# Kernel tuning notes

Hardware: AMD Instinct MI355X
Metric: run time of the kernel (lower is better)

Reference implementation:

```python
import jax
import jax.numpy as jnp
from jax import lax
import numpy as np

D_MODEL = 1024
BATCH = 2
SEQ = 8192
DEPTH = 1

MEM_LEN = 256
ROPE_THETA = 500000.0
LN_EPS = 1e-5
ALPHA = (2.0 * DEPTH) ** 0.25
BETA = (8.0 * DEPTH) ** -0.25
GMLP_WIDTH = D_MODEL
GMLP_GROUPS = 8
GMLP_CHUNK = 128
NSA_HEADS = 16
NSA_HEAD_DIM = D_MODEL // NSA_HEADS
NSA_KV_HEADS = 4
NSA_GROUP = NSA_HEADS // NSA_KV_HEADS
NSA_KV_DIM = NSA_KV_HEADS * NSA_HEAD_DIM
ROT_DIM = NSA_HEAD_DIM // 4
CMP_BLOCK = 32
CMP_STRIDE = 16
CMP_HIDDEN = 4 * NSA_HEAD_DIM
SLC_BLOCK = 64
N_SELECT = 16
WINDOW = 512
Q_BLOCK = 128
XATTN_HEADS = 4
XATTN_HEAD_DIM = D_MODEL // XATTN_HEADS
D_FF = 4 * D_MODEL
IN_SIZES = (GMLP_WIDTH, GMLP_WIDTH, NSA_HEADS * NSA_HEAD_DIM, 6 * NSA_KV_DIM, 3 * NSA_HEADS, D_MODEL, D_MODEL)
IN_COLS = sum(IN_SIZES)


def layer_norm(x, g, b):
    xf = x.astype(jnp.float32)
    mu = jnp.mean(xf, axis=-1, keepdims=True)
    var = jnp.mean(jnp.square(xf - mu), axis=-1, keepdims=True)
    y = (xf - mu) * lax.rsqrt(var + LN_EPS) * g.astype(jnp.float32) + b.astype(jnp.float32)
    return y.astype(x.dtype)


def masked_softmax(s, mask):
    s = jnp.where(mask, s.astype(jnp.float32), -1e30)
    p = jax.nn.softmax(s, axis=-1)
    return jnp.where(mask, p, 0.0)


def partial_rope(x, pos):
    half = ROT_DIM // 2
    inv = ROPE_THETA ** (-jnp.arange(half, dtype=jnp.float32) / half)
    ang = pos.astype(jnp.float32)[..., None] * inv
    cos = jnp.cos(ang)[:, :, None, :]
    sin = jnp.sin(ang)[:, :, None, :]
    xf = x.astype(jnp.float32)
    x1, x2, rest = xf[..., :half], xf[..., half:ROT_DIM], xf[..., ROT_DIM:]
    out = jnp.concatenate([x1 * cos - x2 * sin, x2 * cos + x1 * sin, rest], axis=-1)
    return out.astype(x.dtype)


def gmlp_spatial_gating(u, v, ln_g, ln_b, w_s, b_s):
    B, S, C = v.shape
    v = layer_norm(v, ln_g, ln_b)
    vg = v.reshape(B, S // GMLP_CHUNK, GMLP_CHUNK, GMLP_GROUPS, C // GMLP_GROUPS)
    w = jnp.tril(w_s)
    mixed = jnp.einsum('gts,bnsgc->bntgc', w, vg) + b_s.T[None, None, :, :, None]
    return u * mixed.reshape(B, S, C)


def compress_blocks(k, pe, w1, b1, w2, b2):
    B, S = k.shape[:2]
    n_cmp = (S - CMP_BLOCK) // CMP_STRIDE + 1
    idx = CMP_STRIDE * np.arange(n_cmp)[:, None] + np.arange(CMP_BLOCK)[None, :]
    blocks = k[:, idx] + pe[None, None, :, None, :]
    flat = blocks.transpose(0, 1, 3, 2, 4).reshape(B, n_cmp, NSA_KV_HEADS, CMP_BLOCK * NSA_HEAD_DIM)
    h = jax.nn.gelu(flat @ w1 + b1)
    return h @ w2 + b2


def nsa_attention(q, k_cmp, v_cmp, k_slc, v_slc, k_win, v_win, g_nsa, positions,
                  cmp_k_pe, cmp_k_w1, cmp_k_b1, cmp_k_w2, cmp_k_b2,
                  cmp_v_pe, cmp_v_w1, cmp_v_b1, cmp_v_w2, cmp_v_b2):
    B, S = q.shape[:2]
    dt = q.dtype
    n_cmp = (S - CMP_BLOCK) // CMP_STRIDE + 1
    n_slc = S // SLC_BLOCK
    n_sel = min(N_SELECT, n_slc)
    n_qb = S // Q_BLOCK
    scale = NSA_HEAD_DIM ** -0.5

    q = partial_rope(q, positions).reshape(B, S, NSA_KV_HEADS, NSA_GROUP, NSA_HEAD_DIM)
    k_slc = partial_rope(k_slc, positions)
    k_win = partial_rope(k_win, positions)
    cmp_start = CMP_STRIDE * np.arange(n_cmp)
    cmp_end = cmp_start + CMP_BLOCK - 1
    kc = partial_rope(compress_blocks(k_cmp, cmp_k_pe, cmp_k_w1, cmp_k_b1, cmp_k_w2, cmp_k_b2), positions[:, cmp_end])
    vc = compress_blocks(v_cmp, cmp_v_pe, cmp_v_w1, cmp_v_b1, cmp_v_w2, cmp_v_b2)

    slc_start = SLC_BLOCK * np.arange(n_slc)
    overlap = jnp.asarray(((cmp_start[:, None] <= slc_start[None, :] + SLC_BLOCK - 1)
                           & (cmp_end[:, None] >= slc_start[None, :])).astype(np.float32))

    ks_blocks = k_slc.reshape(B, n_slc, SLC_BLOCK, NSA_KV_HEADS, NSA_HEAD_DIM).transpose(0, 3, 1, 2, 4)
    vs_blocks = v_slc.reshape(B, n_slc, SLC_BLOCK, NSA_KV_HEADS, NSA_HEAD_DIM).transpose(0, 3, 1, 2, 4)
    pad = ((0, 0), (WINDOW, 0), (0, 0), (0, 0))
    kw_pad = jnp.pad(k_win, pad)
    vw_pad = jnp.pad(v_win, pad)
    gates = jax.nn.sigmoid(g_nsa.astype(jnp.float32)).astype(dt).reshape(B, S, NSA_KV_HEADS, NSA_GROUP, 3)
    b_ix = jnp.arange(B)[:, None, None, None]
    h_ix = jnp.arange(NSA_KV_HEADS)[None, :, None, None]
    cmp_end_j = jnp.asarray(cmp_end)
    blk = jnp.arange(n_slc)
    m_sel = n_sel * SLC_BLOCK

    def query_block(qb):
        q0 = qb * Q_BLOCK
        t = q0 + jnp.arange(Q_BLOCK)
        qblk = lax.dynamic_slice_in_dim(q, q0, Q_BLOCK, axis=1)
        gblk = lax.dynamic_slice_in_dim(gates, q0, Q_BLOCK, axis=1)
        s_c = jnp.einsum('bqhgd,bnhd->bhgqn', qblk, kc) * scale
        p_c = masked_softmax(s_c, cmp_end_j[None, :] <= t[:, None])
        o_c = jnp.einsum('bhgqn,bnhd->bqhgd', p_c.astype(dt), vc)
        p_slc = jnp.einsum('bhgqn,nj->bhqj', p_c, overlap)
        cur = t // SLC_BLOCK
        valid = blk[None, :] <= cur[:, None]
        forced = (blk[None, :] == 0) | (blk[None, :] == cur[:, None]) | (blk[None, :] == cur[:, None] - 1)
        score = jnp.where(forced, jnp.inf, jnp.where(valid, p_slc, -jnp.inf))
        _, sel = lax.top_k(score, n_sel)
        k_sel = ks_blocks[b_ix, h_ix, sel].reshape(B, NSA_KV_HEADS, Q_BLOCK, m_sel, NSA_HEAD_DIM)
        v_sel = vs_blocks[b_ix, h_ix, sel].reshape(B, NSA_KV_HEADS, Q_BLOCK, m_sel, NSA_HEAD_DIM)
        kpos = (sel[..., None] * SLC_BLOCK + jnp.arange(SLC_BLOCK)).reshape(B, NSA_KV_HEADS, 1, Q_BLOCK, m_sel)
        s_s = jnp.einsum('bqhgd,bhqmd->bhgqm', qblk, k_sel) * scale
        p_s = masked_softmax(s_s, kpos <= t[:, None])
        o_s = jnp.einsum('bhgqm,bhqmd->bqhgd', p_s.astype(dt), v_sel)
        kw = lax.dynamic_slice_in_dim(kw_pad, q0, Q_BLOCK + WINDOW, axis=1)
        vw = lax.dynamic_slice_in_dim(vw_pad, q0, Q_BLOCK + WINDOW, axis=1)
        kpos_w = q0 - WINDOW + jnp.arange(Q_BLOCK + WINDOW)
        diff = t[:, None] - kpos_w[None, :]
        mask_w = (diff >= 0) & (diff < WINDOW) & (kpos_w[None, :] >= 0)
        s_w = jnp.einsum('bqhgd,bkhd->bhgqk', qblk, kw) * scale
        p_w = masked_softmax(s_w, mask_w)
        o_w = jnp.einsum('bhgqk,bkhd->bqhgd', p_w.astype(dt), vw)
        return gblk[..., 0:1] * o_c + gblk[..., 1:2] * o_s + gblk[..., 2:3] * o_w

    o = lax.map(query_block, jnp.arange(n_qb))
    return o.transpose(1, 0, 2, 3, 4, 5).reshape(B, S, NSA_HEADS * NSA_HEAD_DIM)


def memory_cross_attention(h, mem, w_q, w_kv, w_o):
    B, S, _ = h.shape
    M = mem.shape[1]
    q = (h @ w_q).reshape(B, S, XATTN_HEADS, XATTN_HEAD_DIM)
    k, v = jnp.split(mem @ w_kv, 2, axis=-1)
    k = k.reshape(B, M, XATTN_HEADS, XATTN_HEAD_DIM)
    v = v.reshape(B, M, XATTN_HEADS, XATTN_HEAD_DIM)
    s = jnp.einsum('bshd,bmhd->bhsm', q, k).astype(jnp.float32) * (XATTN_HEAD_DIM ** -0.5)
    p = jax.nn.softmax(s, axis=-1).astype(h.dtype)
    o = jnp.einsum('bhsm,bmhd->bshd', p, v).reshape(B, S, D_MODEL)
    return o @ w_o


def setup_inputs(seed: int = 0) -> dict:
    key = jax.random.key(seed)
    ks = iter(jax.random.split(key, 48))
    L = DEPTH

    def nrm(shape, scale):
        return scale * jax.random.normal(next(ks), shape, jnp.float32)

    def gain(shape):
        return 1.0 + nrm(shape, 0.02)

    fl = CMP_BLOCK * NSA_HEAD_DIM
    return {
        'x': nrm((BATCH, SEQ, D_MODEL), 1.0),
        'mem': nrm((BATCH, MEM_LEN, D_MODEL), 1.0),
        'positions': jnp.broadcast_to(jnp.arange(SEQ, dtype=jnp.int32), (BATCH, SEQ)),
        'ln_in_g': gain((D_MODEL,)),
        'ln_in_b': nrm((D_MODEL,), 0.02),
        'w_in': nrm((L, D_MODEL, IN_COLS), D_MODEL ** -0.5),
        'gmlp_ln_g': gain((L, GMLP_WIDTH)),
        'gmlp_ln_b': nrm((L, GMLP_WIDTH), 0.02),
        'gmlp_ws': nrm((L, GMLP_GROUPS, GMLP_CHUNK, GMLP_CHUNK), GMLP_CHUNK ** -0.5),
        'gmlp_bs': gain((L, GMLP_GROUPS, GMLP_CHUNK)),
        'cmp_k_pe': nrm((L, CMP_BLOCK, NSA_HEAD_DIM), 0.02),
        'cmp_k_w1': nrm((L, fl, CMP_HIDDEN), fl ** -0.5),
        'cmp_k_b1': nrm((L, CMP_HIDDEN), 0.02),
        'cmp_k_w2': nrm((L, CMP_HIDDEN, NSA_HEAD_DIM), CMP_HIDDEN ** -0.5),
        'cmp_k_b2': nrm((L, NSA_HEAD_DIM), 0.02),
        'cmp_v_pe': nrm((L, CMP_BLOCK, NSA_HEAD_DIM), 0.02),
        'cmp_v_w1': nrm((L, fl, CMP_HIDDEN), fl ** -0.5),
        'cmp_v_b1': nrm((L, CMP_HIDDEN), 0.02),
        'cmp_v_w2': nrm((L, CMP_HIDDEN, NSA_HEAD_DIM), CMP_HIDDEN ** -0.5),
        'cmp_v_b2': nrm((L, NSA_HEAD_DIM), 0.02),
        'w_out': nrm((L, D_MODEL, D_MODEL), BETA * D_MODEL ** -0.5),
        'ln1_g': gain((L, D_MODEL)),
        'ln1_b': nrm((L, D_MODEL), 0.02),
        'w_xq': nrm((L, D_MODEL, D_MODEL), D_MODEL ** -0.5),
        'w_xkv': nrm((L, D_MODEL, 2 * D_MODEL), D_MODEL ** -0.5),
        'w_xo': nrm((L, D_MODEL, D_MODEL), BETA * D_MODEL ** -0.5),
        'ln2_g': gain((L, D_MODEL)),
        'ln2_b': nrm((L, D_MODEL), 0.02),
        'w_ff1': nrm((L, D_MODEL, D_FF), D_MODEL ** -0.5),
        'w_ff2': nrm((L, D_FF, D_MODEL), BETA * D_FF ** -0.5),
        'ln3_g': gain((L, D_MODEL)),
        'ln3_b': nrm((L, D_MODEL), 0.02),
    }


def reference(x, mem, positions, ln_in_g, ln_in_b, w_in, gmlp_ln_g, gmlp_ln_b, gmlp_ws, gmlp_bs,
              cmp_k_pe, cmp_k_w1, cmp_k_b1, cmp_k_w2, cmp_k_b2,
              cmp_v_pe, cmp_v_w1, cmp_v_b1, cmp_v_w2, cmp_v_b2,
              w_out, ln1_g, ln1_b, w_xq, w_xkv, w_xo, ln2_g, ln2_b, w_ff1, w_ff2, ln3_g, ln3_b):
    B, S, _ = x.shape
    split_idx = [int(c) for c in np.cumsum(IN_SIZES)[:-1]]
    h = layer_norm(x, ln_in_g, ln_in_b)
    for l in range(DEPTH):
        z = h @ w_in[l]
        u, v, q, kv, g_nsa, g_a, g_b = jnp.split(z, split_idx, axis=-1)
        y_a = gmlp_spatial_gating(jax.nn.gelu(u), jax.nn.gelu(v), gmlp_ln_g[l], gmlp_ln_b[l], gmlp_ws[l], gmlp_bs[l])
        k_cmp, v_cmp, k_slc, v_slc, k_win, v_win = [
            t.reshape(B, S, NSA_KV_HEADS, NSA_HEAD_DIM) for t in jnp.split(kv, 6, axis=-1)]
# ... rest of the reference not shown
```

## Files before the change

kernel.hip:

```cpp
#include <hip/hip_runtime.h>
#include <hip/hip_cooperative_groups.h>
#include <cstdio>
#include <cstdint>
namespace cg = cooperative_groups;

#define LAS __attribute__((address_space(3)))
typedef unsigned short bf16_t;
typedef short bf16x8 __attribute__((ext_vector_type(8)));
typedef float f32x4 __attribute__((ext_vector_type(4)));
typedef float f32x2 __attribute__((ext_vector_type(2)));
typedef unsigned u32x4 __attribute__((ext_vector_type(4)));
typedef unsigned u32x2 __attribute__((ext_vector_type(2)));

__device__ __forceinline__ unsigned f2bf(float f) { unsigned u = __builtin_bit_cast(unsigned, f); return (u + 0x7fffu + ((u >> 16) & 1u)) >> 16; }
__device__ __forceinline__ unsigned pk2(float lo, float hi) { return f2bf(lo) | (f2bf(hi) << 16); }
__device__ __forceinline__ float bflo(unsigned w) { return __builtin_bit_cast(float, w << 16); }
__device__ __forceinline__ float bfhi(unsigned w) { return __builtin_bit_cast(float, w & 0xffff0000u); }
__device__ __forceinline__ float bf1(bf16_t h) { return __builtin_bit_cast(float, ((unsigned)h) << 16); }
__device__ __forceinline__ float gelu_t(float x) { const float u = x * (1.f + 0.044715f * x * x); const float e = __builtin_amdgcn_exp2f(-2.3022081986f * u); return x * __builtin_amdgcn_rcpf(1.f + e); }
__device__ __forceinline__ float sigm(float x) { return __builtin_amdgcn_rcpf(1.f + __builtin_amdgcn_exp2f(-1.4426950409f * x)); }
__device__ __forceinline__ float wave_sum(float v) {
#pragma unroll
    for (int o = 1; o < 64; o <<= 1) v += __shfl_xor(v, o);
    return v;
// ... 197 lines not shown
#pragma unroll
    for (int j = 0; j < 4; ++j) v[j] = *(const f32x4*)(p + 4 * lane + 256 * j);
}
__device__ __forceinline__ void row_store_f32(const f32x4 (&v)[4], float* p, int lane) {
#pragma unroll
    for (int j = 0; j < 4; ++j) *(f32x4*)(p + 4 * lane + 256 * j) = v[j];
}
__device__ __forceinline__ void row_store_bf16(const f32x4 (&v)[4], bf16_t* p, int lane) {
#pragma unroll
    for (int j = 0; j < 4; ++j) { u32x2 w; w.x = pk2(v[j].x, v[j].y); w.y = pk2(v[j].z, v[j].w); *(u32x2*)(p + 4 * lane + 256 * j) = w; }
}

#define MFMA16(a, b, c) __builtin_amdgcn_mfma_f32_16x16x32_bf16((a), (b), (c), 0, 0, 0)

__device__ __forceinline__ void qk32(const bf16_t* kp, size_t t1off, bf16x8 qf0, bf16x8 qf1, f32x4& s0, f32x4& s1) {
    const bf16x8 k00 = *(const bf16x8*)(kp), k01 = *(const bf16x8*)(kp + 32), k10 = *(const bf16x8*)(kp + t1off), k11 = *(const bf16x8*)(kp + t1off + 32);
    const f32x4 z = {0.f, 0.f, 0.f, 0.f};
    s0 = MFMA16(k00, qf0, z); s0 = MFMA16(k01, qf1, s0); s1 = MFMA16(k10, qf0, z); s1 = MFMA16(k11, qf1, s1);
}
__device__ __forceinline__ void pv32(const bf16_t* vp, size_t dtoff, bf16x8 pb, f32x4 (&o)[4]) {
#pragma unroll
    for (int dt = 0; dt < 4; ++dt) { const u32x2 lo = *(const u32x2*)(vp + dt * dtoff), hi = *(const u32x2*)(vp + dt * dtoff + 16);
        u32x4 w; w.x = lo.x; w.y = lo.y; w.z = hi.x; w.w = hi.y; o[dt] = MFMA16(__builtin_bit_cast(bf16x8, w), pb, o[dt]); }
}
__device__ __forceinline__ unsigned cvtpk(float lo, float hi) { unsigned r; asm volatile("v_cvt_pk_bf16_f32 %0, %1, %2" : "=v"(r) : "v"(lo), "v"(hi)); return r; }
__device__ __forceinline__ bf16x8 pack_p(const float (&p)[8]) { u32x4 w; w.x = cvtpk(p[0], p[1]); w.y = cvtpk(p[2], p[3]); w.z = cvtpk(p[4], p[5]); w.w = cvtpk(p[6], p[7]); return __builtin_bit_cast(bf16x8, w); }
__device__ __forceinline__ float dpp_xor1(float v) { return __builtin_bit_cast(float, __builtin_amdgcn_mov_dpp(__builtin_bit_cast(int, v), 0xB1, 0xF, 0xF, true)); }
__device__ __forceinline__ float dpp_xor2(float v) { return __builtin_bit_cast(float, __builtin_amdgcn_mov_dpp(__builtin_bit_cast(int, v), 0x4E, 0xF, 0xF, true)); }
__device__ __forceinline__ bf16x8 osm_step(f32x4 s0, f32x4 s1, unsigned vm, float& m, float& l, f32x4 (&o)[4]) {
    const float NINF = -__builtin_inff();
#pragma unroll
    for (int e = 0; e < 4; ++e) { s0[e] = ((vm >> e) & 1u) ? s0[e] : NINF; s1[e] = ((vm >> (4 + e)) & 1u) ? s1[e] : NINF; }
    float mx = fmaxf(fmaxf(fmaxf(s0[0], s0[1]), fmaxf(s0[2], s0[3])), fmaxf(fmaxf(s1[0], s1[1]), fmaxf(s1[2], s1[3])));
    if (__ballot(mx > m + 8.f) != 0ull) {
        float r = fmaxf(mx, __shfl_xor(mx, 16)); r = fmaxf(r, __shfl_xor(r, 32));
        const float mn = fmaxf(m, r), alpha = __builtin_amdgcn_exp2f(m - mn); m = mn; l *= alpha;
#pragma unroll
        for (int dt = 0; dt < 4; ++dt) o[dt] = o[dt] * alpha;
    }
    float p[8];
#pragma unroll
    for (int e = 0; e < 4; ++e) { p[e] = __builtin_amdgcn_exp2f(s0[e] - m); p[4 + e] = __builtin_amdgcn_exp2f(s1[e] - m); }
    l += ((p[0] + p[1]) + (p[2] + p[3])) + ((p[4] + p[5]) + (p[6] + p[7]));
    return pack_p(p);
}

__device__ __forceinline__ void osm_step64(f32x4 (&s)[4], unsigned vm, float& m, float& l, f32x4 (&o)[4], bf16x8& pb0, bf16x8& pb1) {
    const float NINF = -__builtin_inff();
#pragma unroll
    for (int qd = 0; qd < 4; ++qd)
#pragma unroll
        for (int e = 0; e < 4; ++e) s[qd][e] = ((vm >> (4 * qd + e)) & 1u) ? s[qd][e] : NINF;
    const float mx = fmaxf(fmaxf(fmaxf(fmaxf(s[0][0], s[0][1]), fmaxf(s[0][2], s[0][3])), fmaxf(fmaxf(s[1][0], s[1][1]), fmaxf(s[1][2], s[1][3]))),
                           fmaxf(fmaxf(fmaxf(s[2][0], s[2][1]), fmaxf(s[2][2], s[2][3])), fmaxf(fmaxf(s[3][0], s[3][1]), fmaxf(s[3][2], s[3][3]))));
    if (__ballot(mx > m + 8.f) != 0ull) {
        float r = fmaxf(mx, __shfl_xor(mx, 16)); r = fmaxf(r, __shfl_xor(r, 32));
        const float mn = fmaxf(m, r), alpha = __builtin_amdgcn_exp2f(m - mn); m = mn; l *= alpha;
#pragma unroll
        for (int dt = 0; dt < 4; ++dt) o[dt] = o[dt] * alpha;
    }
    float p[8], q[8];
#pragma unroll
    for (int e = 0; e < 4; ++e) { p[e] = __builtin_amdgcn_exp2f(s[0][e] - m); p[4 + e] = __builtin_amdgcn_exp2f(s[1][e] - m); q[e] = __builtin_amdgcn_exp2f(s[2][e] - m); q[4 + e] = __builtin_amdgcn_exp2f(s[3][e] - m); }
    l += (((p[0] + p[1]) + (p[2] + p[3])) + ((p[4] + p[5]) + (p[6] + p[7]))) + (((q[0] + q[1]) + (q[2] + q[3])) + ((q[4] + q[5]) + (q[6] + q[7])));
    pb0 = pack_p(p); pb1 = pack_p(q);
}

__global__ void __launch_bounds__(512, 2) mk_fwd(Args a) {
    extern __shared__ __attribute__((aligned(16))) unsigned char lds_raw[];
    LAS unsigned char* lds = (LAS unsigned char*)lds_raw;
    cg::grid_group grid = cg::this_grid();
    const int tid = threadIdx.x, lane = tid & 63, wid = __builtin_amdgcn_readfirstlane(tid >> 6);
    const int G = gridDim.x, gw = blockIdx.x * 8 + wid, NGW = G * 8, gtid = blockIdx.x * 512 + tid, NGT = G * 512;
    unsigned char* ws = a.ws; unsigned char* dout = (unsigned char*)a.out;
    const int lo = a.ph_lo, hi = a.ph_hi;
#define IN(k) (lo <= (k) && (k) < hi)
#define SYNC(k) do { if (IN(k) && IN((k) + 1)) grid.sync(); } while (0)
#ifndef PROBE_PH
#define PROBE_PH -1
#endif
#ifndef PROBE_N
#define PROBE_N 2
#endif
#define RPT(k) for (int rp_ = 0; rp_ < ((k) == PROBE_PH ? PROBE_N : 1); ++rp_, ((k) == PROBE_PH && rp_ < PROBE_N) ? grid.sync() : (void)0)
    bf16_t* const Z = (bf16_t*)(ws + WS_Z);
    float* const ROPE = (float*)(dout + DO_ROPE);

    if (IN(0)) RPT(0) {
        LAS float* scr = (LAS float*)(lds + wid * 8448);
        constexpr int I_WIN = 16 * 216, I_XKV = 16 * 64, I_W1 = 32 * 8, I_W2 = 4 * 2, I_WOUT = 16 * 32;
        constexpr int NIT = I_WIN + I_XKV + 2 * I_W1 + 2 * I_W2 + I_WOUT;
        for (int it = gw; it < NIT; it += NGW) { int r = it;
            if (r < I_WIN) { tr_item(a.in[5], 1024, 6704, 6912, (bf16_t*)(dout + DO_WIN_T), scr, r, lane); continue; } r -= I_WIN;
            if (r < I_XKV) { tr_item(a.in[24], 1024, 2048, 2048, (bf16_t*)(dout + DO_WXKV_T), scr, r, lane); continue; } r -= I_XKV;
            if (r < I_W1) { tr_item(a.in[11], 2048, 256, 256, (bf16_t*)(dout + DO_W1KT), scr, r, lane); continue; } r -= I_W1;
            if (r < I_W1) { tr_item(a.in[16], 2048, 256, 256, (bf16_t*)(dout + DO_W1VT), scr, r, lane); continue; } r -= I_W1;
            if (r < I_W2) { tr_item(a.in[13], 256, 64, 64, (bf16_t*)(ws + WS_W2KT), scr, r, lane); continue; } r -= I_W2;
            if (r < I_W2) { tr_item(a.in[18], 256, 64, 64, (bf16_t*)(ws + WS_W2VT), scr, r, lane); continue; } r -= I_W2;
            tr_item(a.in[20], 1024, 1024, 1024, (bf16_t*)(ws + WS_WOUT_T), scr, r, lane);
        }
        for (int m = gw; m < T; m += NGW) { f32x4 v[4]; row_load(v, a.in[0] + (size_t)m * D, lane); ln_apply(v, a.in[3], a.in[4], lane); row_store_bf16(v, (bf16_t*)(dout + DO_H0B) + (size_t)m * D, lane); }
        for (int i = gtid; i < 512 * 1024 / 4; i += NGT) { const f32x4 v = *(const f32x4*)(a.in[1] + 4 * (size_t)i); u32x2 w; w.x = pk2(v.x, v.y); w.y = pk2(v.z, v.w); *(u32x2*)((bf16_t*)(dout + DO_MEMB) + 4 * (size_t)i) = w; }
        for (int i = gtid; i < T * 8; i += NGT) { const int tok = i >> 3, fi = i & 7; const int pos = ((const int*)a.in[2])[tok];
            float inv = 1.0f;
            inv = fi == 1 ? 0.19392274474868576f : inv; inv = fi == 2 ? 0.03760603093086393f : inv; inv = fi == 3 ? 0.007292664737217109f : inv; inv = fi == 4 ? 0.001414213562373095f : inv;
            inv = fi == 5 ? 0.0002742481756762073f : inv; inv = fi == 6 ? 5.318295896944988e-05f : inv; inv = fi == 7 ? 1.031338537721246e-05f : inv;
            const float ang = (float)pos * inv; ROPE[tok * 16 + fi] = cosf(ang); ROPE[tok * 16 + 8 + fi] = sinf(ang); }
        for (int i = gtid; i < 8 * 128 * 128; i += NGT) { const int t = (i >> 7) & 127, s = i & 127; const float w = a.in[8][i]; ((bf16_t*)(ws + WS_WSTRIL))[i] = (bf16_t)(s <= t ? f2bf(w) : 0u); }
        for (int job = blockIdx.x; job < 64; job += G) if (tid < 256) { const int mat = job >> 5, ks = job & 31; const float* pe = a.in[mat ? 15 : 10] + ks * 64; const float* w1 = a.in[mat ? 16 : 11] + (size_t)ks * 64 * 256 + tid; float sum = 0.f;
#pragma unroll 16
            for (int k = 0; k < 64; ++k) sum += pe[k] * w1[(size_t)k * 256];
            ((float*)(ws + WS_C1P))[job * 256 + tid] = sum; }
    }
    SYNC(0);

    if (IN(1)) RPT(1) {
        { pg8::Gemm g{(const bf16_t*)(dout + DO_H0B), (const bf16_t*)(dout + DO_WIN_T), T, ZC, D, D}; pg8::StaticOrder So; So.init(T, ZC, G, (int)blockIdx.x);
          pg8::EpiBf16<0> E{Z, ZC, nullptr, 1.f}; pg8::gemm_phase<pg8::EpiBf16<0>, pg8::StaticOrder, true>(lds, g, So, E); }
        { pg8::Gemm g{(const bf16_t*)(dout + DO_MEMB), (const bf16_t*)(dout + DO_WXKV_T), 512, 2048, D, D}; pg8::StaticOrder So; So.init(512, 2048, G, (G - 1) - (int)blockIdx.x);
          pg8::EpiBf16<0> E{(bf16_t*)(dout + DO_XKV), 2048, nullptr, 1.f}; pg8::gemm_phase<pg8::EpiBf16<0>, pg8::StaticOrder, true>(lds, g, So, E); }
    }
    SYNC(1);

    if (IN(2)) RPT(2) {
        bf16_t* const KCMPT = (bf16_t*)(ws + WS_KCMPT); bf16_t* const VCMPT = (bf16_t*)(ws + WS_VCMPT);
        for (int tok = gw; tok < T; tok += NGW) {
            bf16_t* zr = Z + (size_t)tok * ZC; const int b = tok >> 13, t = tok & 8191;
            float rc[8], rs[8];
            { const f32x4 c0 = *(const f32x4*)(ROPE + tok * 16), c1 = *(const f32x4*)(ROPE + tok * 16 + 4), s0 = *(const f32x4*)(ROPE + tok * 16 + 8), s1 = *(const f32x4*)(ROPE + tok * 16 + 12);
#pragma unroll
              for (int e = 0; e < 4; ++e) { rc[e] = c0[e]; rc[4 + e] = c1[e]; rs[e] = s0[e]; rs[4 + e] = s1[e]; } }
            { const u32x4 w0 = *(const u32x4*)(zr + C_V + 16 * lane), w1 = *(const u32x4*)(zr + C_V + 16 * lane + 8); float f[16];
#pragma unroll
              for (int e = 0; e < 4; ++e) { f[2 * e] = bflo(w0[e]); f[2 * e + 1] = bfhi(w0[e]); f[8 + 2 * e] = bflo(w1[e]); f[8 + 2 * e + 1] = bfhi(w1[e]); }
              float s = 0.f;
#pragma unroll
              for (int e = 0; e < 16; ++e) { f[e] = gelu_t(f[e]); s += f[e]; }
              const float mean = wave_sum(s) * (1.f / 1024.f); float s2 = 0.f;
#pragma unroll
              for (int e = 0; e < 16; ++e) { f[e] -= mean; s2 += f[e] * f[e]; }
              const float rstd = 1.f / sqrtf(wave_sum(s2) * (1.f / 1024.f) + LN_EPS);
              const float* gg = a.in[6] + 16 * lane; const float* bb = a.in[7] + 16 * lane; u32x4 o0, o1;
#pragma unroll
              for (int e = 0; e < 4; ++e) { o0[e] = pk2(f[2 * e] * rstd * gg[2 * e] + bb[2 * e], f[2 * e + 1] * rstd * gg[2 * e + 1] + bb[2 * e + 1]);
                                            o1[e] = pk2(f[8 + 2 * e] * rstd * gg[8 + 2 * e] + bb[8 + 2 * e], f[9 + 2 * e] * rstd * gg[9 + 2 * e] + bb[9 + 2 * e]); }
              *(u32x4*)(zr + C_V + 16 * lane) = o0; *(u32x4*)(zr + C_V + 16 * lane + 8) = o1; }
            { const u32x4 w0 = *(const u32x4*)(zr + C_Q + 16 * lane), w1 = *(const u32x4*)(zr + C_Q + 16 * lane + 8); float f[16];
#pragma unroll
              for (int e = 0; e < 4; ++e) { f[2 * e] = bflo(w0[e]); f[2 * e + 1] = bfhi(w0[e]); f[8 + 2 * e] = bflo(w1[e]); f[8 + 2 * e + 1] = bfhi(w1[e]); }
              if ((lane & 3) == 0) {
#pragma unroll
                  for (int i = 0; i < 8; ++i) { const float x1 = f[i], x2 = f[8 + i]; f[i] = x1 * rc[i] - x2 * rs[i]; f[8 + i] = x2 * rc[i] + x1 * rs[i]; } }
              u32x4 o0, o1;
#pragma unroll
              for (int e = 0; e < 4; ++e) { o0[e] = pk2(f[2 * e] * QSCALE, f[2 * e + 1] * QSCALE); o1[e] = pk2(f[8 + 2 * e] * QSCALE, f[9 + 2 * e] * QSCALE); }
              *(u32x4*)(zr + C_Q + 16 * lane) = o0; *(u32x4*)(zr + C_Q + 16 * lane + 8) = o1; }
            { const int h = lane >> 4, r = lane & 15; const size_t bh = (size_t)(b * 4 + h);
              const f32x4 rcl = *(const f32x4*)(ROPE + tok * 16 + 4 * (r & 1)), rsl = *(const f32x4*)(ROPE + tok * 16 + 8 + 4 * (r & 1));
#pragma unroll
              for (int sg = 0; sg < 6; ++sg) {
                  const u32x2 w = *(const u32x2*)(zr + C_KCMP + sg * 256 + 4 * lane);
                  if (sg == 0) *(u32x2*)(KCMPT + (bh * 8192 + t) * 64 + 4 * r) = w;
                  else if (sg == 1) *(u32x2*)(VCMPT + (bh * 8192 + t) * 64 + 4 * r) = w;
                  else if (sg == 2 || sg == 4) {
                      float x[4] = {bflo(w.x), bfhi(w.x), bflo(w.y), bfhi(w.y)}; float y[4];
#pragma unroll
                      for (int e = 0; e < 4; ++e) { const float other = __shfl_xor(x[e], 2); const float c = rcl[e], sn = rsl[e];
// ... 218 lines not shown
                const int nb_s = (int)wgum[4];
                const bf16_t* ksb = Z + (size_t)b * S * ZC + C_KSLC + kvh * 64; const bf16_t* vsb = Z + (size_t)b * S * ZC + C_VSLC + kvh * 64;
                WAITV(0);
                for (int pre = 0; pre < 3 && pre < nb_s; ++pre) { const size_t ro = (size_t)(64 * (int)blist[pre]) * ZC; ISSUE(pre, ksb + ro, vsb + ro, ZC); }
                for (int n = 0; n < nb_s; ++n) { const int slot = n & 3; const int jj = blist[n]; PIPE_WAIT(n, nb_s);
                    if (n + 3 < nb_s) { const size_t ro = (size_t)(64 * (int)blist[n + 3]) * ZC; ISSUE(n + 3, ksb + ro, vsb + ro, ZC); }
                    const unsigned uw = jj < 32 ? um[0] : (jj < 64 ? um[1] : (jj < 96 ? um[2] : um[3]));
                    if ((uw >> (jj & 31)) & 1u) { const unsigned mw = jj < 32 ? mysel[0] : (jj < 64 ? mysel[1] : (jj < 96 ? mysel[2] : mysel[3])); const bool mine = (mw >> (jj & 31)) & 1u;
                        unsigned vm = mine ? 0xFFFFu : 0u;
                        if (jj >= (t0 >> 6)) { vm = 0u;
#pragma unroll
                            for (int qd = 0; qd < 4; ++qd)
#pragma unroll
                                for (int e = 0; e < 4; ++e) vm |= (mine && (64 * jj + 16 * qd + 4 * q4 + e <= t)) ? (1u << (4 * qd + e)) : 0u; }
                        BLOCK64(slot, vm, m, l, o); } }
                l += __shfl_xor(l, 16); l += __shfl_xor(l, 32); const float sc2 = (l > 0.f ? 1.f / l : 0.f) * gsl;
#pragma unroll
                for (int dt = 0; dt < 4; ++dt) yb[dt] = yb[dt] + o[dt] * sc2;
            }
            {
                float m = -1e30f, l = 0.f; f32x4 o[4];
#pragma unroll
                for (int dt = 0; dt < 4; ++dt) o[dt] = (f32x4){0.f, 0.f, 0.f, 0.f};
                const int kws = ((t0w - 511 > 0) ? (t0w - 511) : 0) & ~63; const int nb_w = ((t0w + 31 - kws) >> 6) + 1;
                const bf16_t* kwb = Z + ((size_t)b * S + kws) * ZC + C_KWIN + kvh * 64; const bf16_t* vwb = Z + ((size_t)b * S + kws) * ZC + C_VWIN + kvh * 64;
                WAITV(0); __builtin_amdgcn_s_barrier();
                for (int pre = 0; pre < 3 && pre < nb_w; ++pre) ISSUE(pre, kwb + (size_t)(64 * pre) * ZC, vwb + (size_t)(64 * pre) * ZC, ZC);
                for (int n = 0; n < nb_w; ++n) { const int slot = n & 3; PIPE_WAIT(n, nb_w);
                    if (n + 3 < nb_w) ISSUE(n + 3, kwb + (size_t)(64 * (n + 3)) * ZC, vwb + (size_t)(64 * (n + 3)) * ZC, ZC);
                    const int key0 = kws + 64 * n;
                    if (key0 + 63 >= t0 - 511 && key0 <= t0 + 3) {
                        unsigned vm = 0xFFFFu;
                        if (!(key0 + 63 <= t0 && key0 > t0 + 3 - 512)) { vm = 0u;
#pragma unroll
                            for (int qd = 0; qd < 4; ++qd)
#pragma unroll
                                for (int e = 0; e < 4; ++e) { const int kk = key0 + 16 * qd + 4 * q4 + e; vm |= (kk <= t && kk > t - 512) ? (1u << (4 * qd + e)) : 0u; } }
                        BLOCK64(slot, vm, m, l, o); } }
                l += __shfl_xor(l, 16); l += __shfl_xor(l, 32); const float sc2 = (l > 0.f ? 1.f / l : 0.f) * gwn;
#pragma unroll
                for (int dt = 0; dt < 4; ++dt) yb[dt] = yb[dt] + o[dt] * sc2;
            }
#pragma unroll
            for (int dt = 0; dt < 4; ++dt) { const int c = head * 64 + 16 * dt + 4 * q4; const u32x2 mw = *(const u32x2*)(zr + C_U + c), gw2 = *(const u32x2*)(zr + C_GB + c);
                u32x2 o2; o2.x = pk2(bflo(mw.x) + sigm(bflo(gw2.x)) * yb[dt][0], bfhi(mw.x) + sigm(bfhi(gw2.x)) * yb[dt][1]); o2.y = pk2(bflo(mw.y) + sigm(bflo(gw2.y)) * yb[dt][2], bfhi(mw.y) + sigm(bfhi(gw2.y)) * yb[dt][3]);
                *(u32x2*)(MIX + tok * 1024 + c) = o2; }
            __syncthreads();
        }
#undef DMA16
#undef ISSUE
#undef WAITV
#undef PIPE_WAIT
#undef QK_LDS
#undef PV_LDS
#undef BLOCK64
#undef MK8
    }
    SYNC(5);

    if (IN(6)) RPT(6) { pg8::Gemm g{(const bf16_t*)(dout + DO_MIX), (const bf16_t*)(ws + WS_WOUT_T), T, D, D, D}; pg8::StaticOrder So; So.init(T, D, G, (int)blockIdx.x);
        pg8::EpiF32 E{(float*)(ws + WS_ACCF), D}; pg8::gemm_phase<pg8::EpiF32, pg8::StaticOrder, true>(lds, g, So, E); }
    SYNC(6);

    if (IN(7)) RPT(7) {
        for (int m = gw; m < T; m += NGW) { f32x4 v[4], ac[4]; row_load(v, a.in[0] + (size_t)m * D, lane); row_load(ac, (const float*)(ws + WS_ACCF) + (size_t)m * D, lane); ln_apply(v, a.in[3], a.in[4], lane);
#pragma unroll
            for (int jx = 0; jx < 4; ++jx) v[jx] = v[jx] * ALPHA + ac[jx];
            ln_apply(v, a.in[21], a.in[22], lane); row_store_f32(v, (float*)(ws + WS_HF) + (size_t)m * D, lane); row_store_bf16(v, (bf16_t*)(ws + WS_HB) + (size_t)m * D, lane); }
        LAS float* scr = (LAS float*)(lds + wid * 8448);
        constexpr int I_SQ = 16 * 32, I_F1 = 16 * 128, I_F2 = 64 * 32;
        for (int it = gw; it < 2 * I_SQ + I_F1 + I_F2; it += NGW) { int r = it;
            if (r < I_SQ) { tr_item(a.in[23], 1024, 1024, 1024, (bf16_t*)(ws + WS_WXQ_T), scr, r, lane); continue; } r -= I_SQ;
            if (r < I_SQ) { tr_item(a.in[25], 1024, 1024, 1024, (bf16_t*)(ws + WS_WXO_T), scr, r, lane); continue; } r -= I_SQ;
            if (r < I_F1) { tr_item(a.in[28], 1024, 4096, 4096, (bf16_t*)(ws + WS_WFF1_T), scr, r, lane); continue; } r -= I_F1;
            tr_item(a.in[29], 4096, 1024, 1024, (bf16_t*)(ws + WS_WFF2_T), scr, r, lane); }
    }
    SYNC(7);

    if (IN(8)) RPT(8) { pg8::Gemm g{(const bf16_t*)(ws + WS_HB), (const bf16_t*)(ws + WS_WXQ_T), T, D, D, D}; pg8::StaticOrder So; So.init(T, D, G, (int)blockIdx.x);
        pg8::EpiBf16<0> E{(bf16_t*)(ws + WS_XQ), D, nullptr, XSCALE}; pg8::gemm_phase<pg8::EpiBf16<0>, pg8::StaticOrder, true>(lds, g, So, E); }
    SYNC(8);

    if (IN(9)) RPT(9) {
        const bf16_t* XQ = (const bf16_t*)(ws + WS_XQ); const bf16_t* XKV = (const bf16_t*)(dout + DO_XKV); const bf16_t* XVT = (const bf16_t*)(dout + DO_XVT); bf16_t* XO = (bf16_t*)(ws + WS_XO);
        const int j = lane & 15, q4 = lane >> 4;
        for (int u = gw; u < 4096; u += NGW) { const int hx = u & 3, tok0 = (u >> 2) * 16, b = tok0 >> 13;
            bf16x8 qf[8];
#pragma unroll
            for (int ks = 0; ks < 8; ++ks) qf[ks] = *(const bf16x8*)(XQ + (size_t)(tok0 + j) * 1024 + hx * 256 + 32 * ks + 8 * q4);
            f32x4 s[16];
#pragma unroll
            for (int kt = 0; kt < 16; ++kt) { const bf16_t* kp = XKV + (size_t)(b * 256 + 16 * kt + j) * 2048 + hx * 256 + 8 * q4; s[kt] = (f32x4){0.f, 0.f, 0.f, 0.f};
#pragma unroll
                for (int ks = 0; ks < 8; ++ks) s[kt] = MFMA16(*(const bf16x8*)(kp + 32 * ks), qf[ks], s[kt]); }
            float mx = -1e30f;
#pragma unroll
            for (int kt = 0; kt < 16; ++kt) mx = fmaxf(fmaxf(mx, fmaxf(s[kt][0], s[kt][1])), fmaxf(s[kt][2], s[kt][3]));
            mx = fmaxf(mx, __shfl_xor(mx, 16)); mx = fmaxf(mx, __shfl_xor(mx, 32));
            float l = 0.f; bf16x8 pf[8];
#pragma unroll
            for (int kk = 0; kk < 8; ++kk) { float p[8];
#pragma unroll
                for (int e = 0; e < 4; ++e) { p[e] = __builtin_amdgcn_exp2f(s[2 * kk][e] - mx); p[4 + e] = __builtin_amdgcn_exp2f(s[2 * kk + 1][e] - mx); l += p[e] + p[4 + e]; }
                pf[kk] = pack_p(p); }
            l += __shfl_xor(l, 16); l += __shfl_xor(l, 32); const float invl = 1.f / l;
#pragma unroll 2
            for (int dt = 0; dt < 16; ++dt) { f32x4 o = {0.f, 0.f, 0.f, 0.f}; const bf16_t* vp = XVT + (size_t)(b * 1024 + hx * 256 + 16 * dt + j) * 256 + 4 * q4;
#pragma unroll
                for (int kk = 0; kk < 8; ++kk) { const u32x2 vlo = *(const u32x2*)(vp + 32 * kk), vhi = *(const u32x2*)(vp + 32 * kk + 16); u32x4 w; w.x = vlo.x; w.y = vlo.y; w.z = vhi.x; w.w = vhi.y;
                    o = MFMA16(__builtin_bit_cast(bf16x8, w), pf[kk], o); }
                u32x2 ow; ow.x = pk2(o[0] * invl, o[1] * invl); ow.y = pk2(o[2] * invl, o[3] * invl);
                *(u32x2*)(XO + (size_t)(tok0 + j) * 1024 + hx * 256 + 16 * dt + 4 * q4) = ow; }
        }
    }
    SYNC(9);

    if (IN(10)) RPT(10) { pg8::Gemm g{(const bf16_t*)(ws + WS_XO), (const bf16_t*)(ws + WS_WXO_T), T, D, D, D}; pg8::StaticOrder So; So.init(T, D, G, (int)blockIdx.x);
        pg8::EpiF32 E{(float*)(ws + WS_ACCF), D}; pg8::gemm_phase<pg8::EpiF32, pg8::StaticOrder, true>(lds, g, So, E); }
    SYNC(10);

    if (IN(11)) RPT(11) {
        for (int m = gw; m < T; m += NGW) { f32x4 v[4], ac[4]; row_load(v, (const float*)(ws + WS_HF) + (size_t)m * D, lane); row_load(ac, (const float*)(ws + WS_ACCF) + (size_t)m * D, lane);
#pragma unroll
            for (int jx = 0; jx < 4; ++jx) v[jx] = v[jx] * ALPHA + ac[jx];
            ln_apply(v, a.in[26], a.in[27], lane); row_store_f32(v, (float*)(ws + WS_HF) + (size_t)m * D, lane); row_store_bf16(v, (bf16_t*)(ws + WS_HB) + (size_t)m * D, lane); }
    }
    SYNC(11);

    if (IN(12)) RPT(12) { pg8::Gemm g{(const bf16_t*)(ws + WS_HB), (const bf16_t*)(ws + WS_WFF1_T), T, FF, D, D}; pg8::StaticOrder So; So.init(T, FF, G, (int)blockIdx.x);
        pg8::EpiBf16<3> E{(bf16_t*)(ws + WS_FFB), FF, nullptr, 1.f}; pg8::gemm_phase<pg8::EpiBf16<3>, pg8::StaticOrder, true>(lds, g, So, E); }
    SYNC(12);

    if (IN(13)) RPT(13) { pg8::Gemm g{(const bf16_t*)(ws + WS_FFB), (const bf16_t*)(ws + WS_WFF2_T), T, D, FF, FF}; pg8::StaticOrder So; So.init(T, D, G, (int)blockIdx.x);
        pg8::EpiF32 E{a.out, D}; pg8::gemm_phase<pg8::EpiF32, pg8::StaticOrder, true>(lds, g, So, E); }
    SYNC(13);

    if (IN(14)) RPT(14) {
        for (int m = gw; m < T; m += NGW) { f32x4 v[4], ac[4]; row_load(v, (const float*)(ws + WS_HF) + (size_t)m * D, lane); row_load(ac, a.out + (size_t)m * D, lane);
#pragma unroll
            for (int jx = 0; jx < 4; ++jx) v[jx] = v[jx] * ALPHA + ac[jx];
            ln_apply(v, a.in[30], a.in[31], lane); row_store_f32(v, a.out + (size_t)m * D, lane); }
    }
#undef IN
#undef SYNC
}

constexpr int NPHASE = 15;
extern "C" void kernel_launch(void* const* d_in, const int* in_sizes, int n_in, void* d_out, int out_size, void* d_ws, size_t ws_size, hipStream_t stream) {
    static int grid = 0;
    if (grid == 0) {
        if (n_in != 32 || out_size != T * D || ws_size < 256 * MiB) { fprintf(stderr, "kernel_launch: unexpected shapes (n_in %d out %d ws %zu)\n", n_in, out_size, ws_size); grid = -1; return; }
        int dev = 0, cus = 0, per_cu = 0;
        hipGetDevice(&dev); hipDeviceGetAttribute(&cus, hipDeviceAttributeMultiprocessorCount, dev);
        hipFuncSetAttribute((const void*)mk_fwd, hipFuncAttributeMaxDynamicSharedMemorySize, LDS_BYTES);
        hipOccupancyMaxActiveBlocksPerMultiprocessor(&per_cu, (const void*)mk_fwd, 512, LDS_BYTES);
        (void)hipGetLastError();
        if (per_cu < 1) fprintf(stderr, "kernel_launch: occupancy query says %d blocks per CU\n", per_cu);
        grid = cus > 0 ? cus : 256;
    }
    if (grid < 0) return;
    Args a{};
    for (int i = 0; i < 32; ++i) a.in[i] = (const float*)d_in[i];
    a.out = (float*)d_out; a.ws = (unsigned char*)d_ws; a.ph_lo = 0; a.ph_hi = NPHASE;
    void* args[] = {&a};
    hipError_t e = hipLaunchCooperativeKernel((const void*)mk_fwd, dim3(grid), dim3(512), args, LDS_BYTES, stream);
    if (e != hipSuccess) fprintf(stderr, "cooperative launch failed: %s (grid %d)\n", hipGetErrorString(e), grid);
}
```

Before: 2.256 ms.

## Stage cross-attention V tiles in LDS with async loads and transposed reads

The memory cross-attention phase now assigns one block per 128-token tile and head. All 8 waves share V chunks that are streamed into double-buffered LDS via global_load_lds and read with ds_read_b64_tr_b16, instead of each wave reading a pre-transposed V copy from global memory. The V loads are issued while the QK^T scores and softmax are computed, which overlaps memory traffic with compute and cuts redundant global reads. It adds block barriers and 64 accumulator registers per lane, which may raise register pressure. The probe macro also gains a bitmask option.

Result: faster. 2.165 ms (-4.0%).

```diff
diff --git a/kernel.hip b/kernel.hip
--- a/kernel.hip
+++ b/kernel.hip
@@ -303,7 +303,11 @@
 #ifndef PROBE_N
 #define PROBE_N 2
 #endif
-#define RPT(k) for (int rp_ = 0; rp_ < ((k) == PROBE_PH ? PROBE_N : 1); ++rp_, ((k) == PROBE_PH && rp_ < PROBE_N) ? grid.sync() : (void)0)
+#ifndef PROBE_MASK
+#define PROBE_MASK 0
+#endif
+#define PRB(k) ((k) == PROBE_PH || ((PROBE_MASK >> (k)) & 1))
+#define RPT(k) for (int rp_ = 0; rp_ < (PRB(k) ? PROBE_N : 1); ++rp_, (PRB(k) && rp_ < PROBE_N) ? grid.sync() : (void)0)
     bf16_t* const Z = (bf16_t*)(ws + WS_Z);
     float* const ROPE = (float*)(dout + DO_ROPE);
 
@@ -688,17 +692,49 @@
     SYNC(8);
 
     if (IN(9)) RPT(9) {
-        const bf16_t* XQ = (const bf16_t*)(ws + WS_XQ); const bf16_t* XKV = (const bf16_t*)(dout + DO_XKV); const bf16_t* XVT = (const bf16_t*)(dout + DO_XVT); bf16_t* XO = (bf16_t*)(ws + WS_XO);
+        const bf16_t* XQ = (const bf16_t*)(ws + WS_XQ); const bf16_t* XKV = (const bf16_t*)(dout + DO_XKV); bf16_t* XO = (bf16_t*)(ws + WS_XO);
         const int j = lane & 15, q4 = lane >> 4;
-        for (int u = gw; u < 4096; u += NGW) { const int hx = u & 3, tok0 = (u >> 2) * 16, b = tok0 >> 13;
+        const unsigned ldsb = (unsigned)(uintptr_t)lds;
+        const unsigned kadr0 = (unsigned)(j * 128 + ((q4 ^ (j & 7)) << 4)), kadr1 = (unsigned)(j * 128 + (((4 + q4) ^ (j & 7)) << 4));
+        const int vrow = 4 * q4 + (j >> 2);
+        unsigned vadr4[4];
+#pragma unroll
+        for (int dtl = 0; dtl < 4; ++dtl) vadr4[dtl] = (unsigned)(vrow * 128 + (((2 * dtl + ((lane & 3) >> 1)) ^ (vrow & 7)) << 4) + 8 * (lane & 1));
+#define WAITV(n) asm volatile("s_waitcnt vmcnt(" #n ")" ::: "memory")
+#define X_ISSUE(st) do { const int st_ = (st); const int sl_ = st_ & 1; \
+            if (st_ < 4) { const bf16_t* gb_ = kvb + (size_t)(64 * st_) * 2048; \
+                _Pragma("unroll") for (int q_ = 0; q_ < 4; ++q_) { const int row_ = 8 * wid + (lane >> 3); const int ch_ = (lane & 7) ^ (lane >> 3); \
+                    __builtin_amdgcn_global_load_lds((const unsigned*)(gb_ + (size_t)row_ * 2048 + 64 * q_ + ch_ * 8), (LAS unsigned*)(lds + sl_ * 32768 + q_ * 8192 + wid * 1024), 16, 0, 0); } } \
+            else { const bf16_t* gb_ = kvb + (size_t)(64 * (st_ & 3)) * 2048 + 1024; \
+                _Pragma("unroll") for (int q_ = 0; q_ < 4; ++q_) { const int row_ = 8 * wid + (lane >> 3); const int ch_ = (lane & 7) ^ (lane >> 3); \
+                    __builtin_amdgcn_global_load_lds((const unsigned*)(gb_ + (size_t)row_ * 2048 + 64 * q_ + ch_ * 8), (LAS unsigned*)(lds + sl_ * 32768 + q_ * 8192 + wid * 1024), 16, 0, 0); } } } while (0)
+#define X_WAIT(n) do { WAITV(0); __builtin_amdgcn_s_barrier(); asm volatile("" ::: "memory"); } while (0)
+#define MK8(lo, hi) __builtin_bit_cast(bf16x8, (u32x4){(lo).x, (lo).y, (hi).x, (hi).y})
+#define X_VGRP(slot, d0, pfa, pfb) do { const unsigned sb_ = (unsigned)((slot) * 32768 + ((d0) >> 2) * 8192) + ldsb; \
+            const unsigned a0_ = vadr4[0] + sb_, a1_ = vadr4[1] + sb_, a2_ = vadr4[2] + sb_, a3_ = vadr4[3] + sb_; \
+            u32x2 v0_, v1_, v2_, v3_, v4_, v5_, v6_, v7_, v8_, v9_, v10_, v11_, v12_, v13_, v14_, v15_; \
+            asm volatile("ds_read_b64_tr_b16 %0, %16\n\tds_read_b64_tr_b16 %1, %16 offset:2048\n\tds_read_b64_tr_b16 %2, %16 offset:4096\n\tds_read_b64_tr_b16 %3, %16 offset:6144\n\t" \
+                         "ds_read_b64_tr_b16 %4, %17\n\tds_read_b64_tr_b16 %5, %17 offset:2048\n\tds_read_b64_tr_b16 %6, %17 offset:4096\n\tds_read_b64_tr_b16 %7, %17 offset:6144\n\t" \
+                         "ds_read_b64_tr_b16 %8, %18\n\tds_read_b64_tr_b16 %9, %18 offset:2048\n\tds_read_b64_tr_b16 %10, %18 offset:4096\n\tds_read_b64_tr_b16 %11, %18 offset:6144\n\t" \
+                         "ds_read_b64_tr_b16 %12, %19\n\tds_read_b64_tr_b16 %13, %19 offset:2048\n\tds_read_b64_tr_b16 %14, %19 offset:4096\n\tds_read_b64_tr_b16 %15, %19 offset:6144\n\ts_waitcnt lgkmcnt(0)" \
+                         : "=&v"(v0_), "=&v"(v1_), "=&v"(v2_), "=&v"(v3_), "=&v"(v4_), "=&v"(v5_), "=&v"(v6_), "=&v"(v7_), "=&v"(v8_), "=&v"(v9_), "=&v"(v10_), "=&v"(v11_), "=&v"(v12_), "=&v"(v13_), "=&v"(v14_), "=&v"(v15_) \
+                         : "v"(a0_), "v"(a1_), "v"(a2_), "v"(a3_) : "memory"); \
+            o[(d0)] = MFMA16(MK8(v0_, v1_), pfa, o[(d0)]); o[(d0)] = MFMA16(MK8(v2_, v3_), pfb, o[(d0)]); o[(d0) + 1] = MFMA16(MK8(v4_, v5_), pfa, o[(d0) + 1]); o[(d0) + 1] = MFMA16(MK8(v6_, v7_), pfb, o[(d0) + 1]); \
+            o[(d0) + 2] = MFMA16(MK8(v8_, v9_), pfa, o[(d0) + 2]); o[(d0) + 2] = MFMA16(MK8(v10_, v11_), pfb, o[(d0) + 2]); o[(d0) + 3] = MFMA16(MK8(v12_, v13_), pfa, o[(d0) + 3]); o[(d0) + 3] = MFMA16(MK8(v14_, v15_), pfb, o[(d0) + 3]); } while (0)
+        for (int u = blockIdx.x; u < 512; u += G) {
+            const int hx = u & 3, tile = u >> 2, tok0 = 128 * tile + 16 * wid, b = tile >> 6;
+            const bf16_t* kvb = XKV + (size_t)(b * 256) * 2048 + hx * 256;
             bf16x8 qf[8];
 #pragma unroll
             for (int ks = 0; ks < 8; ++ks) qf[ks] = *(const bf16x8*)(XQ + (size_t)(tok0 + j) * 1024 + hx * 256 + 32 * ks + 8 * q4);
+            WAITV(0); __builtin_amdgcn_s_barrier(); asm volatile("" ::: "memory");
+            X_ISSUE(4); X_ISSUE(5);
             f32x4 s[16];
 #pragma unroll
-            for (int kt = 0; kt < 16; ++kt) { const bf16_t* kp = XKV + (size_t)(b * 256 + 16 * kt + j) * 2048 + hx * 256 + 8 * q4; s[kt] = (f32x4){0.f, 0.f, 0.f, 0.f};
-#pragma unroll
-                for (int ks = 0; ks < 8; ++ks) s[kt] = MFMA16(*(const bf16x8*)(kp + 32 * ks), qf[ks], s[kt]); }
+            for (int kt = 0; kt < 16; ++kt) { const bf16_t* kp = kvb + (size_t)(16 * kt + j) * 2048 + 8 * q4; f32x4 acc = {0.f, 0.f, 0.f, 0.f};
+#pragma unroll
+                for (int ks = 0; ks < 8; ++ks) acc = MFMA16(*(const bf16x8*)(kp + 32 * ks), qf[ks], acc);
+                s[kt] = acc; }
             float mx = -1e30f;
 #pragma unroll
             for (int kt = 0; kt < 16; ++kt) mx = fmaxf(fmaxf(mx, fmaxf(s[kt][0], s[kt][1])), fmaxf(s[kt][2], s[kt][3]));
@@ -710,14 +746,26 @@
                 for (int e = 0; e < 4; ++e) { p[e] = __builtin_amdgcn_exp2f(s[2 * kk][e] - mx); p[4 + e] = __builtin_amdgcn_exp2f(s[2 * kk + 1][e] - mx); l += p[e] + p[4 + e]; }
                 pf[kk] = pack_p(p); }
             l += __shfl_xor(l, 16); l += __shfl_xor(l, 32); const float invl = 1.f / l;
-#pragma unroll 2
-            for (int dt = 0; dt < 16; ++dt) { f32x4 o = {0.f, 0.f, 0.f, 0.f}; const bf16_t* vp = XVT + (size_t)(b * 1024 + hx * 256 + 16 * dt + j) * 256 + 4 * q4;
-#pragma unroll
-                for (int kk = 0; kk < 8; ++kk) { const u32x2 vlo = *(const u32x2*)(vp + 32 * kk), vhi = *(const u32x2*)(vp + 32 * kk + 16); u32x4 w; w.x = vlo.x; w.y = vlo.y; w.z = vhi.x; w.w = vhi.y;
-                    o = MFMA16(__builtin_bit_cast(bf16x8, w), pf[kk], o); }
-                u32x2 ow; ow.x = pk2(o[0] * invl, o[1] * invl); ow.y = pk2(o[2] * invl, o[3] * invl);
+            f32x4 o[16];
+#pragma unroll
+            for (int dt = 0; dt < 16; ++dt) o[dt] = (f32x4){0.f, 0.f, 0.f, 0.f};
+#pragma unroll
+            for (int vb = 0; vb < 4; ++vb) {
+                if (vb != 1) WAITV(0);
+                __builtin_amdgcn_s_barrier(); asm volatile("" ::: "memory");
+                if (vb == 1) X_ISSUE(6);
+                if (vb == 2) X_ISSUE(7);
+                X_VGRP(vb & 1, 0, pf[2 * vb], pf[2 * vb + 1]); X_VGRP(vb & 1, 4, pf[2 * vb], pf[2 * vb + 1]); X_VGRP(vb & 1, 8, pf[2 * vb], pf[2 * vb + 1]); X_VGRP(vb & 1, 12, pf[2 * vb], pf[2 * vb + 1]); }
+#pragma unroll
+            for (int dt = 0; dt < 16; ++dt) { u32x2 ow; ow.x = cvtpk(o[dt][0] * invl, o[dt][1] * invl); ow.y = cvtpk(o[dt][2] * invl, o[dt][3] * invl);
                 *(u32x2*)(XO + (size_t)(tok0 + j) * 1024 + hx * 256 + 16 * dt + 4 * q4) = ow; }
         }
+        WAITV(0); __syncthreads();
+#undef WAITV
+#undef X_ISSUE
+#undef X_WAIT
+#undef MK8
+#undef X_VGRP
     }
     SYNC(9);
 
```
